# Kernel optimization log

Hardware: AMD Instinct MI355X
Metric: run time of the kernel (lower is better)

## Reference

```python
"""One inference step of a 2-layer hybrid streaming encoder trunk (chunk-causal, CHUNK=64).

Layer 0: short gated convolution mixer (LFM2 style) + SwiGLU FFN.
Layer 1: chunked band attention with clipped relative-position bias (U2 style) + SwiGLU FFN.
Every sub-layer is sandwich-normalised: x = x + RMSNorm_post(f(RMSNorm_pre(x))).

Inputs:
  x_prompt  (BATCH, SEQ, D_MODEL)        first SEQ frames of BATCH new streams (positions 0..SEQ-1)
  x_sample  (DEC_BATCH, DEC_SEQ, D_MODEL) next DEC_SEQ frames of DEC_BATCH running streams (positions PAST_LEN..)
  state_conv (N_CONV_LAYERS, DEC_BATCH, CONV_WIDTH-1, D_MODEL)  last 2 conv-input rows per stream
  cache_k, cache_v (N_ATTN_LAYERS, DEC_BATCH, min(BAND_PAST, PAST_LEN), N_HEADS, HEAD_DIM)
      K/V rows of the newest frames the chunk band can still read
  followed by all weights.

Output tuple:
  y_prompt            (BATCH, SEQ, D_MODEL)
  y_sample            (DEC_BATCH, DEC_SEQ, D_MODEL)
  new_state_conv_p    (N_CONV_LAYERS, BATCH, CONV_WIDTH-1, D_MODEL)   last 2 conv-input rows of the prompt
  new_state_conv_s    (N_CONV_LAYERS, DEC_BATCH, CONV_WIDTH-1, D_MODEL) updated conv buffer of the sample group
  new_cache_k_p, new_cache_v_p (N_ATTN_LAYERS, BATCH, min(BAND_PAST, SEQ), N_HEADS, HEAD_DIM)
  new_cache_k_s, new_cache_v_s (N_ATTN_LAYERS, DEC_BATCH, DEC_SEQ, N_HEADS, HEAD_DIM)  new K/V rows
"""
import jax, jax.numpy as jnp
from jax import lax

D_MODEL = 1024
BATCH = 32
SEQ = 2048
DEPTH = 2
DEC_BATCH = 32
DEC_SEQ = 32
PAST_LEN = 1024

CHUNK = 64
N_MIXERS = 2
N_CONV_LAYERS = (DEPTH + 1) // 2
N_ATTN_LAYERS = DEPTH // 2
CONV_WIDTH = 3
N_HEADS = 16
HEAD_DIM = D_MODEL // N_HEADS
PAST_CHUNKS = 8
BAND_PAST = PAST_CHUNKS * CHUNK
BAND = BAND_PAST + CHUNK
MAX_REL_DIST = 128
D_FF = ((8 * D_MODEL + 3 * 256 - 1) // (3 * 256)) * 256
NORM_EPS = 1e-6
NEG_INF = -1e30


def rmsnorm(x, g):
    xf = x.astype(jnp.float32)
    inv = lax.rsqrt(jnp.mean(xf * xf, axis=-1, keepdims=True) + NORM_EPS)
    return (xf * inv * g.astype(jnp.float32)).astype(x.dtype)


def swiglu_ffn(h, w_gate_up, w_down):
    g, u = jnp.split(h @ w_gate_up, 2, axis=-1)
    return (jax.nn.silu(g) * u) @ w_down


def short_conv_mixer(h, conv_buf, w_in, conv_w, w_out):
    b_gate, c_gate, xh = jnp.split(h @ w_in, 3, axis=-1)
    u = c_gate * xh
    u_ext = jnp.concatenate([conv_buf, u], axis=1)
    T = u.shape[1]
    y = conv_w[0] * u_ext[:, 0:T]
    for tap in range(1, CONV_WIDTH):
        y = y + conv_w[tap] * u_ext[:, tap:tap + T]
    out = (b_gate * y) @ w_out
    return out, u_ext[:, -(CONV_WIDTH - 1):]


def _qkv(h, w_qkv):
    B, T, _ = h.shape
    q, k, v = jnp.split(h @ w_qkv, 3, axis=-1)
    shp = (B, T, N_HEADS, HEAD_DIM)
    return q.reshape(shp), k.reshape(shp), v.reshape(shp)


def _rel_bias(table, q_pos, k_pos):
    rel = jnp.clip(q_pos[:, None] - k_pos[None, :], -MAX_REL_DIST, MAX_REL_DIST) + MAX_REL_DIST
    return table[:, rel].astype(jnp.float32)


def _attend(q, k, v, bias, valid):
    s = jnp.einsum('bqhd,bkhd->bhqk', q, k).astype(jnp.float32) * (HEAD_DIM ** -0.5) + bias
    s = jnp.where(valid, s, NEG_INF)
    p = jax.nn.softmax(s, axis=-1)
    return jnp.einsum('bhqk,bkhd->bqhd', p.astype(v.dtype), v)


def chunk_attention_prompt(h, w_qkv, w_o, table):
    B, S, _ = h.shape
    nc = S // CHUNK
    q, k, v = _qkv(h, w_qkv)
    q_chunks = q.reshape(B, nc, CHUNK, N_HEADS, HEAD_DIM)
    pad = ((0, 0), (BAND_PAST, 0), (0, 0), (0, 0))
    k_pad = jnp.pad(k, pad)
    v_pad = jnp.pad(v, pad)
    band_pos = jnp.arange(BAND)
    bias = _rel_bias(table, jnp.arange(CHUNK) + BAND_PAST, band_pos)

    def one_chunk(c):
        q_c = lax.dynamic_index_in_dim(q_chunks, c, axis=1, keepdims=False)
        k_c = lax.dynamic_slice_in_dim(k_pad, c * CHUNK, BAND, axis=1)
        v_c = lax.dynamic_slice_in_dim(v_pad, c * CHUNK, BAND, axis=1)
        valid = (c * CHUNK - BAND_PAST + band_pos) >= 0
        return _attend(q_c, k_c, v_c, bias, valid)

    o = lax.map(one_chunk, jnp.arange(nc))
    o = jnp.moveaxis(o, 0, 1).reshape(B, S, D_MODEL)
    rows = min(BAND_PAST, S)
    return o @ w_o, k[:, S - rows:], v[:, S - rows:]


def chunk_attention_sample(h, cache_k, cache_v, w_qkv, w_o, table):
    B, T, _ = h.shape
    R = cache_k.shape[1]
    q, k, v = _qkv(h, w_qkv)
    k_all = jnp.concatenate([cache_k, k], axis=1)
    v_all = jnp.concatenate([cache_v, v], axis=1)
    bias = _rel_bias(table, R + jnp.arange(T), jnp.arange(R + T))
    o = _attend(q, k_all, v_all, bias, True).reshape(B, T, D_MODEL)
    return o @ w_o, k, v


def setup_inputs(seed: int = 0) -> dict:
    key = jax.random.key(seed)
    ks = jax.random.split(key, 20)
    f32 = jnp.float32

    def nrm(k, shape, scale):
        return jax.random.normal(k, shape, f32) * scale

    kv_rows = min(BAND_PAST, PAST_LEN)
    d_inv = D_MODEL ** -0.5
    return {
        'x_prompt': nrm(ks[0], (BATCH, SEQ, D_MODEL), 1.0),
        'x_sample': nrm(ks[1], (DEC_BATCH, DEC_SEQ, D_MODEL), 1.0),
        'state_conv': nrm(ks[2], (N_CONV_LAYERS, DEC_BATCH, CONV_WIDTH - 1, D_MODEL), 1.0),
        'cache_k': nrm(ks[3], (N_ATTN_LAYERS, DEC_BATCH, kv_rows, N_HEADS, HEAD_DIM), 1.0),
        'cache_v': nrm(ks[4], (N_ATTN_LAYERS, DEC_BATCH, kv_rows, N_HEADS, HEAD_DIM), 1.0),
        'conv_w_in': nrm(ks[5], (N_CONV_LAYERS, D_MODEL, 3 * D_MODEL), d_inv),
        'conv_kernel': nrm(ks[6], (N_CONV_LAYERS, CONV_WIDTH, D_MODEL), CONV_WIDTH ** -0.5),
        'conv_w_out': nrm(ks[7], (N_CONV_LAYERS, D_MODEL, D_MODEL), d_inv),
        'attn_w_qkv': nrm(ks[8], (N_ATTN_LAYERS, D_MODEL, 3 * D_MODEL), d_inv),
        'attn_w_o': nrm(ks[9], (N_ATTN_LAYERS, D_MODEL, D_MODEL), d_inv),
        'attn_rel_bias': nrm(ks[10], (N_ATTN_LAYERS, N_HEADS, 2 * MAX_REL_DIST + 1), 0.5),
        'norm_mix_pre': 1.0 + nrm(ks[11], (DEPTH, D_MODEL), 0.05),
        'norm_mix_post': 1.0 + nrm(ks[12], (DEPTH, D_MODEL), 0.05),
        'norm_ffn_pre': 1.0 + nrm(ks[13], (DEPTH, D_MODEL), 0.05),
        'norm_ffn_post': 1.0 + nrm(ks[14], (DEPTH, D_MODEL), 0.05),
        'ffn_w_gate_up': nrm(ks[15], (DEPTH, D_MODEL, 2 * D_FF), d_inv),
        'ffn_w_down': nrm(ks[16], (DEPTH, D_FF, D_MODEL), D_FF ** -0.5),
    }


def reference(x_prompt, x_sample, state_conv, cache_k, cache_v, conv_w_in, conv_kernel, conv_w_out,
              attn_w_qkv, attn_w_o, attn_rel_bias, norm_mix_pre, norm_mix_post, norm_ffn_pre,
              norm_ffn_post, ffn_w_gate_up, ffn_w_down):
    xp, xs = x_prompt, x_sample
    conv_p, conv_s, kp_l, vp_l, ks_l, vs_l = [], [], [], [], [], []
    for i in range(DEPTH):
        j = i // N_MIXERS
        hp = rmsnorm(xp, norm_mix_pre[i])
        hs = rmsnorm(xs, norm_mix_pre[i])
        if i % N_MIXERS == 0:
            zero_buf = jnp.zeros((xp.shape[0], CONV_WIDTH - 1, D_MODEL), xp.dtype)
            mp, bp = short_conv_mixer(hp, zero_buf, conv_w_in[j], conv_kernel[j], conv_w_out[j])
            ms, bs = short_conv_mixer(hs, state_conv[j], conv_w_in[j], conv_kernel[j], conv_w_out[j])
            conv_p.append(bp)
            conv_s.append(bs)
        else:
            mp, kp, vp = chunk_attention_prompt(hp, attn_w_qkv[j], attn_w_o[j], attn_rel_bias[j])
            ms, kn, vn = chunk_attention_sample(hs, cache_k[j], cache_v[j], attn_w_qkv[j], attn_w_o[j],
                                                attn_rel_bias[j])
            kp_l.append(kp)
            vp_l.append(vp)
            ks_l.append(kn)
            vs_l.append(vn)
        xp = xp + rmsnorm(mp, norm_mix_post[i])
        xs = xs + rmsnorm(ms, norm_mix_post[i])
        fp = swiglu_ffn(rmsnorm(xp, norm_ffn_pre[i]), ffn_w_gate_up[i], ffn_w_down[i])
        fs = swiglu_ffn(rmsnorm(xs, norm_ffn_pre[i]), ffn_w_gate_up[i], ffn_w_down[i])
        xp = xp + rmsnorm(fp, norm_ffn_post[i])
        xs = xs + rmsnorm(fs, norm_ffn_post[i])
    return (xp, xs, jnp.stack(conv_p), jnp.stack(conv_s), jnp.stack(kp_l), jnp.stack(vp_l),
            jnp.stack(ks_l), jnp.stack(vs_l))
```

## Files before the change

kernel.hip:

```cpp
#include <hip/hip_runtime.h>
#include <hip/hip_cooperative_groups.h>
#include <cstdio>
#include <cstdint>
namespace cg = cooperative_groups;
namespace pg8 {
#define PG8_LAS __attribute__((address_space(3)))
typedef unsigned short bf16_t;
typedef short bf16x8 __attribute__((ext_vector_type(8)));
typedef float f32x4 __attribute__((ext_vector_type(4)));
typedef unsigned u32x4 __attribute__((ext_vector_type(4)));
constexpr int BM = 256, BK = 64, HALF = 128, HTB = HALF * BK * 2  , STAGE_BYTES = 8 * HTB, NXCD = 8, WGM = 8;

__host__ __device__ __forceinline__ int lds_byte(int r, int c) { const int st = (r >> 4) * 2 + (c >> 5), rr = r & 15, cc = c & 31, ob = rr * 64 + cc * 2; return st * 1024 + (ob ^ (((ob >> 9) & 1) << 5)); }
__host__ __device__ __forceinline__ void stage_rc(int b, int& R, int& C) { const int st = b / 1024, sb = b % 1024, swz = sb ^ (((sb >> 9) & 1) << 5); R = (st >> 1) * 16 + swz / 64; C = (st & 1) * 32 + (swz % 64) / 2; }
__host__ __device__ __forceinline__ int perm32(int rho) { const int n = rho >> 4, i = rho & 15; return 8 * (i >> 2) + 4 * n + (i & 3); }

struct Unit { int pm, pn; };
struct Gemm { const bf16_t* A; const bf16_t* Bt; int M, N, K; };

struct StaticOrder {
    int nM, nN, nwg, G, c;
    __host__ __device__ void init(int M, int N, int G_, int c_) { nM = M / BM; nN = N / BM; nwg = nM * nN; G = G_; c = c_; }
    __host__ __device__ bool next(int i, Unit& u) const {
        const long L = (long)i * G + c; if (L >= nwg) return false;
// ... 123 lines not shown
            PG8_LDB(B0, 1, 0); PG8_SCHED; PG8_LDA(At, 1, 0); PG8_STAGE(PG8_SA(0, 1), a2 + hstep, voffA);
            PG8_WAIT_L(8); PG8_BAR; PG8_WAIT_L(0); PG8_MMA(0, 0, At, B0); PG8_BAR; PG8_SCHED;
            PG8_LDB(B1, 1, 1); PG8_STAGE(PG8_SB(1, 0), b3, voffB);
            PG8_BAR; PG8_WAIT_L(0); PG8_MMA(0, 1, At, B1); PG8_BAR;
            PG8_LDA(At, 1, 1); PG8_STAGE(PG8_SA(1, 0), a3, voffA);
            PG8_BAR; PG8_WAIT_L(0); PG8_MMA(1, 0, At, B0); PG8_BAR; PG8_SCHED;
            PG8_STAGE(PG8_SB(1, 1), b3 + hstep, voffB);
            PG8_WAIT_V(6); PG8_BAR; PG8_MMA(1, 1, At, B1); PG8_BAR;
            }
        }
        if constexpr (ALIGN_EPI) { if (wr == 0) PG8_BAR; }
        if constexpr (!Epi::AFTER_DRAIN) { E(acc, cur, wr, wc, fr, fq); S.done(cur); }
        if (!has_next) break;
#pragma unroll
        for (int a = 0; a < 2; ++a)
#pragma unroll
            for (int b = 0; b < 2; ++b)
#pragma unroll
                for (int m = 0; m < 4; ++m)
#pragma unroll
                    for (int n = 0; n < 2; ++n) acc[a][b][m][n] = (f32x4){0.f, 0.f, 0.f, 0.f};
        cur = nxt; cA = nA; cB = nB; ++ui;
        if constexpr (ALIGN_EPI) { if (wr == 1) PG8_BAR; }
    }
    PG8_WAIT_V(0);
    if constexpr (!ALIGN_EPI) { if (wr == 0) PG8_BAR; }
    PG8_BAR;
    if constexpr (Epi::AFTER_DRAIN) { E.fused(acc, cur, wr, wc, fr, fq, lds, wid, lane); S.done(cur); }
#undef PG8_SA
#undef PG8_SB
#undef PG8_STAGE
#undef PG8_LDA
#undef PG8_LDB
#undef PG8_MMA
#undef PG8_WAIT_V
#undef PG8_WAIT_L
#undef PG8_BAR
#undef PG8_SCHED
}
}

#define LAS __attribute__((address_space(3)))
typedef unsigned short bf16_t;
typedef unsigned u32x4 __attribute__((ext_vector_type(4)));
typedef unsigned u32x2 __attribute__((ext_vector_type(2)));
typedef float f32x4 __attribute__((ext_vector_type(4)));
typedef float f32x16 __attribute__((ext_vector_type(16)));
typedef short bf16x8 __attribute__((ext_vector_type(8)));
typedef short s16x4 __attribute__((ext_vector_type(4)));

constexpr int D = 1024, NB = 32, SEQ = 2048, DB = 32, DS = 32, NH = 16, HD = 64, DFF = 2816;
constexpr int MP = NB * SEQ;
constexpr int MS = DB * DS;
constexpr int M = MP + MS;
constexpr int CROWS = 512;
constexpr float EPS = 1e-6f;
constexpr float LOG2E = 1.4426950408889634f;
constexpr float QSCALE = 0.125f * LOG2E;
constexpr int NWAVES = 8;
#ifndef REP_KVOUT
#define REP_KVOUT 1
#endif
#ifndef REP_SAMPLE
#define REP_SAMPLE 1
#endif
#ifndef REP_PROMPT
#define REP_PROMPT 1
#endif

constexpr size_t O_Y = 0;
constexpr size_t O_CONVP = (size_t)M * D;
constexpr size_t O_CONVS = O_CONVP + 65536;
constexpr size_t O_KP = O_CONVS + 65536;
constexpr size_t O_VP = O_KP + (size_t)NB * CROWS * D;
constexpr size_t O_KS = O_VP + (size_t)NB * CROWS * D;
constexpr size_t O_VS = O_KS + (size_t)MS * D;
constexpr size_t O_END = O_VS + (size_t)MS * D;

constexpr size_t MiB = 1u << 20;
constexpr size_t WS_WIN = 0, WS_WOUT = 6 * MiB, WS_WGU0 = 8 * MiB, WS_WGU1 = 19 * MiB, WS_WD0 = 30 * MiB, WS_WD1 = 30 * MiB + 5632 * 1024,
                 WS_WQKV = 41 * MiB, WS_WO = 47 * MiB, WS_KC = 50 * MiB, WS_VC = 82 * MiB, WS_CTL = 120 * MiB;
constexpr size_t WS_XN = 128 * MiB, WS_A = 258 * MiB, WS_B = 388 * MiB, WS_C = 518 * MiB, WS_MO = 648 * MiB, WS_O = 128 * MiB  , WS_XR = 778 * MiB, WS_END = 908 * MiB;

constexpr int LDS_BYTES = 131072 + 8192;

__device__ __forceinline__ float bf2f(unsigned short b) { return __uint_as_float(((unsigned)b) << 16); }
__device__ __forceinline__ float bflo(unsigned w) { return __uint_as_float(w << 16); }
__device__ __forceinline__ float bfhi(unsigned w) { return __uint_as_float(w & 0xffff0000u); }
__device__ __forceinline__ unsigned pk2(float lo, float hi) { return pg8::cvt_pk_bf16(lo, hi); }
__device__ __forceinline__ float wave_sum(float v) {
#pragma unroll
    for (int o = 1; o < 64; o <<= 1) v += __shfl_xor(v, o);
    return v;
}

namespace pg8 {
struct EpiConvIn {
    static constexpr bool PERM = true, AFTER_DRAIN = false;
    bf16_t* Bg; bf16_t* U;
    __device__ __forceinline__ void operator()(const f32x4 (&acc)[2][2][4][2], const Unit& u, int wr, int wc, int fr, int fq) const {
        const int row0 = u.pm * BM + wr * 64 + fr;
        if (u.pn < 4) {
            const int col0 = u.pn * BM + wc * 32 + 8 * fq;
#pragma unroll
            for (int ai = 0; ai < 2; ++ai)
#pragma unroll
                for (int m = 0; m < 4; ++m) { bf16_t* rowp = Bg + (size_t)(row0 + ai * HALF + m * 16) * 1024 + col0;
#pragma unroll
                    for (int bj = 0; bj < 2; ++bj) { const f32x4 v0 = acc[ai][bj][m][0], v1 = acc[ai][bj][m][1];
                        u32x4 w; w.x = cvt_pk_bf16(v0[0], v0[1]); w.y = cvt_pk_bf16(v0[2], v0[3]); w.z = cvt_pk_bf16(v1[0], v1[1]); w.w = cvt_pk_bf16(v1[2], v1[3]);
                        *(u32x4*)(rowp + bj * HALF) = w; } }
        } else {
            const int col0 = (u.pn - 4) * HALF + wc * 32 + 8 * fq;
#pragma unroll
            for (int ai = 0; ai < 2; ++ai)
#pragma unroll
                for (int m = 0; m < 4; ++m) { bf16_t* rowp = U + (size_t)(row0 + ai * HALF + m * 16) * 1024 + col0;
                    const f32x4 v0 = acc[ai][0][m][0] * acc[ai][1][m][0], v1 = acc[ai][0][m][1] * acc[ai][1][m][1];
                    u32x4 w; w.x = cvt_pk_bf16(v0[0], v0[1]); w.y = cvt_pk_bf16(v0[2], v0[3]); w.z = cvt_pk_bf16(v1[0], v1[1]); w.w = cvt_pk_bf16(v1[2], v1[3]);
                    *(u32x4*)(rowp) = w; }
        }
    }
};
struct EpiSwiGLU {
    static constexpr bool PERM = true, AFTER_DRAIN = false;
    bf16_t* H;
    __device__ __forceinline__ float act(float g, float uu) const { return g * uu * __builtin_amdgcn_rcpf(1.0f + __builtin_amdgcn_exp2f(-1.4426950408889634f * g)); }
    __device__ __forceinline__ void operator()(const f32x4 (&acc)[2][2][4][2], const Unit& u, int wr, int wc, int fr, int fq) const {
        const int row0 = u.pm * BM + wr * 64 + fr;
        const int col0 = u.pn * HALF + wc * 32 + 8 * fq;
#pragma unroll
        for (int ai = 0; ai < 2; ++ai)
#pragma unroll
            for (int m = 0; m < 4; ++m) { bf16_t* rowp = H + (size_t)(row0 + ai * HALF + m * 16) * 2816 + col0;
                const f32x4 g0 = acc[ai][0][m][0], g1 = acc[ai][0][m][1], u0 = acc[ai][1][m][0], u1 = acc[ai][1][m][1];
                u32x4 w; w.x = cvt_pk_bf16(act(g0[0], u0[0]), act(g0[1], u0[1])); w.y = cvt_pk_bf16(act(g0[2], u0[2]), act(g0[3], u0[3]));
                w.z = cvt_pk_bf16(act(g1[0], u1[0]), act(g1[1], u1[1])); w.w = cvt_pk_bf16(act(g1[2], u1[2]), act(g1[3], u1[3]));
                *(u32x4*)(rowp) = w; }
    }
};
}

struct Args {
    const float *x_prompt, *x_sample, *state_conv, *cache_k, *cache_v, *conv_w_in, *conv_kernel, *conv_w_out, *attn_w_qkv, *attn_w_o, *attn_rel_bias,
        *norm_mix_pre, *norm_mix_post, *norm_ffn_pre, *norm_ffn_post, *ffn_w_gate_up, *ffn_w_down;
    float* out; unsigned char* ws;
};

template <int MODE> __device__ __forceinline__ int dest_row(int n) {
    if (MODE == 1) { const int hh = n / DFF, rem = n - hh * DFF; return ((rem >> 7) << 8) + (hh << 7) + (rem & 127); }
    if (MODE == 2) { if (n < 1024) return n; const int np = n - 1024, hh = np >> 10, rem = np & 1023; return 1024 + ((rem >> 7) << 8) + (hh << 7) + (rem & 127); }
    return n;
}
template <int MODE> __device__ __forceinline__ void transpose_item(const float* W, int K, int N, bf16_t* WT, LAS float* scr, int item, int lane) {
    const int nblk = N / 32, kb = item / nblk, nb = item % nblk, k0 = 64 * kb, n0 = 32 * nb;
#pragma unroll 8
    for (int i = 0; i < 32; ++i) { const int kk = 2 * i + (lane >> 5); scr[kk * 33 + (lane & 31)] = W[(size_t)(k0 + kk) * N + n0 + (lane & 31)]; }
    asm volatile("s_waitcnt lgkmcnt(0)" ::: "memory");
    const int c = lane & 7; const int drow = dest_row<MODE>(n0);
#pragma unroll
    for (int j = 0; j < 4; ++j) { const int n = (lane >> 3) + 8 * j; const LAS float* s = scr + (8 * c) * 33 + n;
        u32x4 o; o.x = pk2(s[0 * 33], s[1 * 33]); o.y = pk2(s[2 * 33], s[3 * 33]); o.z = pk2(s[4 * 33], s[5 * 33]); o.w = pk2(s[6 * 33], s[7 * 33]);
        *(u32x4*)(WT + (size_t)(drow + n) * K + k0 + 8 * c) = o; }
    asm volatile("s_waitcnt lgkmcnt(0)" ::: "memory");
}

__device__ __forceinline__ void norm_row(const float* xrow, const float* g, bf16_t* orow, int lane) {
// ... 198 lines not shown
    __syncthreads();
    const float cfar = tab[256];
    f32x16 negf;
#pragma unroll
    for (int i = 0; i < 16; ++i) negf[i] = cfar;
    asm volatile("" : "+v"(negf));
    const int qpos = 64 * c + 32 * half + r;
    bool first = true;
    for (int j = j0; j <= j1; ++j) {
        const int bufk = ((j - j0) & 1) * KTILE, bufv = ((j - j0) & 1) * VTILE;
        if (j < j1) { const int nbk = ((j + 1 - j0) & 1) * KTILE, nbv = ((j + 1 - j0) & 1) * VTILE; *(LAS u32x4*)(lds + nbk + kwoff) = kreg; *(LAS u32x4*)(lds + nbv + vwoff) = vreg; ATT_KVOUT(j + 1); }
        if (j + 2 <= j1) { kreg = *(const u32x4*)(kgp + (size_t)(j + 2) * 64 * D); vreg = *(const u32x4*)(vgp + (size_t)(j + 2) * 64 * D); }
        if (j >= c - 8 && j <= c) {
            f32x16 p0, p1;
            bf16x8 ka[4], kb[4];
#pragma unroll
            for (int s = 0; s < 4; ++s) { ka[s] = *(const LAS bf16x8*)(lds + bufk + kroff + 32 * s); kb[s] = *(const LAS bf16x8*)(lds + bufk + kroff + 32 * KROW + 32 * s); }
            if (j <= c - 3) {
                p0 = __builtin_amdgcn_mfma_f32_32x32x16_bf16(ka[0], qf[0], negf, 0, 0, 0);
                p1 = __builtin_amdgcn_mfma_f32_32x32x16_bf16(kb[0], qf[0], negf, 0, 0, 0);
            } else {
                const LAS float* tb = tab + (qpos - 64 * j - 4 * h + 128 - 59);
#pragma unroll
                for (int i = 0; i < 16; ++i) { p0[i] = tb[59 - ((i & 3) + 8 * (i >> 2))] - mrun; p1[i] = tb[59 - 32 - ((i & 3) + 8 * (i >> 2))] - mrun; }
                p0 = __builtin_amdgcn_mfma_f32_32x32x16_bf16(ka[0], qf[0], p0, 0, 0, 0);
                p1 = __builtin_amdgcn_mfma_f32_32x32x16_bf16(kb[0], qf[0], p1, 0, 0, 0);
            }
#pragma unroll
            for (int s = 1; s < 4; ++s) {
                p0 = __builtin_amdgcn_mfma_f32_32x32x16_bf16(ka[s], qf[s], p0, 0, 0, 0);
                p1 = __builtin_amdgcn_mfma_f32_32x32x16_bf16(kb[s], qf[s], p1, 0, 0, 0);
            }
            float ta = max3f(p0[0], p0[1], p1[0]), tb2 = max3f(p0[2], p0[3], p1[1]);
            ta = max3f(ta, p1[2], p1[3]);
#pragma unroll
            for (int i = 4; i < 16; i += 4) { ta = max3f(ta, p0[i], p0[i + 1]); tb2 = max3f(tb2, p0[i + 2], p0[i + 3]); ta = max3f(ta, p1[i], p1[i + 1]); tb2 = max3f(tb2, p1[i + 2], p1[i + 3]); }
            float tm = fmaxf(ta, tb2);
            { auto rr = __builtin_amdgcn_permlane32_swap(__float_as_uint(tm), __float_as_uint(tm), false, false); tm = fmaxf(__uint_as_float(rr[0]), __uint_as_float(rr[1])); }
            if (first || __any(tm > THR)) {
                const float dl = first ? tm : fmaxf(tm, 0.f); mrun += dl;
                const float sc = __builtin_amdgcn_exp2f(-dl); lrun *= sc;
#pragma unroll
                for (int i = 0; i < 16; ++i) { p0[i] -= dl; p1[i] -= dl; o0[i] *= sc; o1[i] *= sc; negf[i] = cfar - mrun; }
                asm volatile("" : "+v"(negf));
                first = false;
            }
            float ps0 = 0.f, ps1 = 0.f;
#pragma unroll
            for (int i = 0; i < 16; ++i) { p0[i] = __builtin_amdgcn_exp2f(p0[i]); p1[i] = __builtin_amdgcn_exp2f(p1[i]); ps0 += p0[i]; ps1 += p1[i]; }
            lrun += ps0 + ps1;
            u32x4 w0, w1, w2, w3;
            w0.x = pk2(p0[0], p0[1]); w0.y = pk2(p0[2], p0[3]); w0.z = pk2(p0[4], p0[5]); w0.w = pk2(p0[6], p0[7]);
            w1.x = pk2(p0[8], p0[9]); w1.y = pk2(p0[10], p0[11]); w1.z = pk2(p0[12], p0[13]); w1.w = pk2(p0[14], p0[15]);
            w2.x = pk2(p1[0], p1[1]); w2.y = pk2(p1[2], p1[3]); w2.z = pk2(p1[4], p1[5]); w2.w = pk2(p1[6], p1[7]);
            w3.x = pk2(p1[8], p1[9]); w3.y = pk2(p1[10], p1[11]); w3.z = pk2(p1[12], p1[13]); w3.w = pk2(p1[14], p1[15]);
            const bf16x8 pf[4] = {__builtin_bit_cast(bf16x8, w0), __builtin_bit_cast(bf16x8, w1), __builtin_bit_cast(bf16x8, w2), __builtin_bit_cast(bf16x8, w3)};
#pragma unroll
            for (int ks = 0; ks < 4; ++ks) {
                const LAS unsigned char* tb = lds + bufv + troff + ks * 16 * 128;
                const s16x4 a_lo = vtr(tb), a_hi = vtr(tb + 8 * 128);
                const LAS unsigned char* tb1 = lds + bufv + (troff ^ 64) + ks * 16 * 128;
                const s16x4 b_lo = vtr(tb1), b_hi = vtr(tb1 + 8 * 128);
                const bf16x8 va = __builtin_shufflevector(a_lo, a_hi, 0, 1, 2, 3, 4, 5, 6, 7), vb = __builtin_shufflevector(b_lo, b_hi, 0, 1, 2, 3, 4, 5, 6, 7);
                o0 = __builtin_amdgcn_mfma_f32_32x32x16_bf16(va, pf[ks], o0, 0, 0, 0);
                o1 = __builtin_amdgcn_mfma_f32_32x32x16_bf16(vb, pf[ks], o1, 0, 0, 0);
            }
        }
        asm volatile("s_waitcnt lgkmcnt(0)\n\ts_barrier" ::: "memory");
    }
    lrun += __shfl_xor(lrun, 32);
    const float inv = 1.0f / lrun;
    bf16_t* orow = Og + (rb + 64 * c + 32 * half + r) * D + hh * HD + 4 * h;
#pragma unroll
    for (int g4 = 0; g4 < 4; ++g4) {
        u32x2 x, y;
        x.x = pk2(o0[4 * g4] * inv, o0[4 * g4 + 1] * inv); x.y = pk2(o0[4 * g4 + 2] * inv, o0[4 * g4 + 3] * inv);
        y.x = pk2(o1[4 * g4] * inv, o1[4 * g4 + 1] * inv); y.y = pk2(o1[4 * g4 + 2] * inv, o1[4 * g4 + 3] * inv);
        *(u32x2*)(orow + 8 * g4) = x; *(u32x2*)(orow + 32 + 8 * g4) = y;
    }
#undef ATT_KVOUT
}
}


__global__ void __launch_bounds__(NWAVES * 64, 2) fwd_kernel(Args a) {
    extern __shared__ __attribute__((aligned(16))) unsigned char lds_raw[];
    cg::grid_group grid = cg::this_grid();
    LAS unsigned char* lds = (LAS unsigned char*)lds_raw;
    const int tid = threadIdx.x, lane = tid & 63, wave = __builtin_amdgcn_readfirstlane(tid >> 6);
    const int G = gridDim.x, gw = blockIdx.x * NWAVES + wave, NGW = G * NWAVES;
    unsigned char* ws = a.ws;
    bf16_t* Win_t = (bf16_t*)(ws + WS_WIN); bf16_t* Wout_t = (bf16_t*)(ws + WS_WOUT);
    bf16_t* Wgu_t0 = (bf16_t*)(ws + WS_WGU0); bf16_t* Wgu_t1 = (bf16_t*)(ws + WS_WGU1);
    bf16_t* Wd_t0 = (bf16_t*)(ws + WS_WD0); bf16_t* Wd_t1 = (bf16_t*)(ws + WS_WD1);
    bf16_t* Wqkv_t = (bf16_t*)(ws + WS_WQKV); bf16_t* Wo_t = (bf16_t*)(ws + WS_WO);
    bf16_t* KC = (bf16_t*)(ws + WS_KC); bf16_t* VC = (bf16_t*)(ws + WS_VC);
    bf16_t* XN = (bf16_t*)(ws + WS_XN); bf16_t* BA = (bf16_t*)(ws + WS_A); bf16_t* BB = (bf16_t*)(ws + WS_B); bf16_t* BC = (bf16_t*)(ws + WS_C);
    bf16_t* MO = (bf16_t*)(ws + WS_MO); bf16_t* OB = (bf16_t*)(ws + WS_O); bf16_t* HB = BA; bf16_t* XR = (bf16_t*)(ws + WS_XR);
    float* Y = a.out + O_Y;
    unsigned* qctr = (unsigned*)(ws + WS_CTL);

    {
        LAS float* scr = (LAS float*)(lds + wave * 16384);
        if (blockIdx.x == 0 && tid == 0) *qctr = 0u;
        constexpr int I_IN = 16 * 96, I_OUT = 16 * 32, I_GU = 16 * 176, I_D = 44 * 32;
        constexpr int NITEMS = 2 * I_IN + 2 * I_OUT + 2 * I_GU + 2 * I_D;
        for (int it = gw; it < NITEMS; it += NGW) {
            int r = it;
            if (r < I_IN) { transpose_item<2>(a.conv_w_in, D, 3 * D, Win_t, scr, r, lane); continue; } r -= I_IN;
            if (r < I_OUT) { transpose_item<0>(a.conv_w_out, D, D, Wout_t, scr, r, lane); continue; } r -= I_OUT;
            if (r < I_GU) { transpose_item<1>(a.ffn_w_gate_up, D, 2 * DFF, Wgu_t0, scr, r, lane); continue; } r -= I_GU;
            if (r < I_GU) { transpose_item<1>(a.ffn_w_gate_up + (size_t)D * 2 * DFF, D, 2 * DFF, Wgu_t1, scr, r, lane); continue; } r -= I_GU;
            if (r < I_D) { transpose_item<0>(a.ffn_w_down, DFF, D, Wd_t0, scr, r, lane); continue; } r -= I_D;
            if (r < I_D) { transpose_item<0>(a.ffn_w_down + (size_t)DFF * D, DFF, D, Wd_t1, scr, r, lane); continue; } r -= I_D;
            if (r < I_IN) { transpose_item<0>(a.attn_w_qkv, D, 3 * D, Wqkv_t, scr, r, lane); continue; } r -= I_IN;
            transpose_item<0>(a.attn_w_o, D, D, Wo_t, scr, r, lane);
        }
        {
            const size_t n8 = (size_t)DB * CROWS * D / 8; const size_t gt = (size_t)blockIdx.x * (NWAVES * 64) + tid, NT = (size_t)G * NWAVES * 64;
            for (size_t i = gt; i < 2 * n8; i += NT) {
                const float* src = i < n8 ? a.cache_k + i * 8 : a.cache_v + (i - n8) * 8; bf16_t* dst = i < n8 ? KC + i * 8 : VC + (i - n8) * 8;
                const f32x4 v0 = *(const f32x4*)src, v1 = *(const f32x4*)(src + 4);
                u32x4 w; w.x = pk2(v0.x, v0.y); w.y = pk2(v0.z, v0.w); w.z = pk2(v1.x, v1.y); w.w = pk2(v1.z, v1.w);
                *(u32x4*)dst = w;
            }
        }
        for (int m = gw; m < M; m += NGW) { const float* xr = m < MP ? a.x_prompt + (size_t)m * D : a.x_sample + (size_t)(m - MP) * D; norm_row(xr, a.norm_mix_pre, XN + (size_t)m * D, lane); }
    }
    grid.sync();
    { pg8::Gemm g{XN, Win_t, M, 3 * D, D}; pg8::StaticOrder S; S.init(M, 3 * D, G, (int)blockIdx.x); pg8::EpiConvIn E{BA, BB};
      pg8::gemm_phase<pg8::EpiConvIn, pg8::StaticOrder, true, true>(lds, g, S, E); }
    grid.sync();
    {
        const f32x4* wp = (const f32x4*)a.conv_kernel + lane;
        f32x4 w0[4], w1[4], w2[4];
#pragma unroll
        for (int j = 0; j < 4; ++j) { w0[j] = wp[64 * j]; w1[j] = wp[256 + 64 * j]; w2[j] = wp[512 + 64 * j]; }
        for (int blk = gw; blk < M / 4; blk += NGW) {
            const int m0 = blk * 4; const bool samp = m0 >= MP; const int t0 = samp ? ((m0 - MP) & 31) : (m0 & 2047); const int b = samp ? ((m0 - MP) >> 5) : (m0 >> 11); const int T = samp ? DS : SEQ;
            const u32x2* up = (const u32x2*)(BB + (size_t)m0 * D) + lane; const u32x2* bp = (const u32x2*)(BA + (size_t)m0 * D) + lane;
            u32x2 ur[6][4], br[4][4];
#pragma unroll
            for (int k = 2; k < 6; ++k)
#pragma unroll
                for (int j = 0; j < 4; ++j) { ur[k][j] = up[(k - 2) * 256 + 64 * j]; br[k - 2][j] = bp[(k - 2) * 256 + 64 * j]; }
            f32x4 h0[4], h1[4];
            if (t0 > 0) {
#pragma unroll
                for (int j = 0; j < 4; ++j) { const u32x2 a0 = up[64 * j - 512], a1 = up[64 * j - 256];
                    h0[j] = (f32x4){bflo(a0.x), bfhi(a0.x), bflo(a0.y), bfhi(a0.y)}; h1[j] = (f32x4){bflo(a1.x), bfhi(a1.x), bflo(a1.y), bfhi(a1.y)}; }
            } else if (samp) {
                const f32x4* st = (const f32x4*)(a.state_conv + (size_t)b * 2 * D) + lane;
#pragma unroll
                for (int j = 0; j < 4; ++j) { h0[j] = st[64 * j]; h1[j] = st[256 + 64 * j]; }
            } else {
#pragma unroll
                for (int j = 0; j < 4; ++j) { h0[j] = (f32x4){0.f, 0.f, 0.f, 0.f}; h1[j] = h0[j]; }
            }
            u32x2* yo = (u32x2*)(BC + (size_t)m0 * D) + lane;
            float* so = (t0 == T - 4) ? a.out + (samp ? O_CONVS : O_CONVP) + (size_t)b * 2 * D : nullptr;
#pragma unroll
            for (int j = 0; j < 4; ++j) {
                f32x4 u2 = h0[j], u1 = h1[j];
#pragma unroll
                for (int k = 0; k < 4; ++k) {
                    const u32x2 uw = ur[k + 2][j]; const f32x4 u0 = (f32x4){bflo(uw.x), bfhi(uw.x), bflo(uw.y), bfhi(uw.y)};
                    const u32x2 bw = br[k][j]; const f32x4 bg = (f32x4){bflo(bw.x), bfhi(bw.x), bflo(bw.y), bfhi(bw.y)};
                    const f32x4 y = bg * (w0[j] * u2 + w1[j] * u1 + w2[j] * u0);
                    u32x2 o; o.x = pk2(y.x, y.y); o.y = pk2(y.z, y.w); yo[k * 256 + 64 * j] = o;
                    if (so && k >= 2) *((f32x4*)(so + (size_t)(k - 2) * D) + lane + 64 * j) = u0;
                    u2 = u1; u1 = u0;
                }
            }
        }
    }
    grid.sync();
    { pg8::Gemm g{BC, Wout_t, M, D, D}; pg8::StaticOrder S; S.init(M, D, G, (int)blockIdx.x); pg8::EpiBf16<0> E{MO, D, nullptr, 0, 0, 1.f};
      pg8::gemm_phase<pg8::EpiBf16<0>, pg8::StaticOrder, true, true>(lds, g, S, E); }
    grid.sync();
    res_pass<0, 0>(a, MO, XR, XN, Y, a.norm_mix_post, a.norm_ffn_pre, gw, NGW, lane);
    grid.sync();
    { pg8::Gemm g{XN, Wgu_t0, M, 2 * DFF, D}; pg8::StaticOrder S; S.init(M, 2 * DFF, G, (int)blockIdx.x); pg8::EpiSwiGLU E{HB};
      pg8::gemm_phase<pg8::EpiSwiGLU, pg8::StaticOrder, true, true>(lds, g, S, E); }
    grid.sync();
    { pg8::Gemm g{HB, Wd_t0, M, D, DFF}; pg8::StaticOrder S; S.init(M, D, G, (int)blockIdx.x); pg8::EpiBf16<0> E{MO, D, nullptr, 0, 0, 1.f};
      pg8::gemm_phase<pg8::EpiBf16<0>, pg8::StaticOrder, true, true>(lds, g, S, E); }
    grid.sync();
    res_pass<1, 0>(a, MO, XR, XN, Y, a.norm_ffn_post, a.norm_mix_pre + D, gw, NGW, lane);
    grid.sync();
    { pg8::Gemm g{XN, Wqkv_t, M, 3 * D, D}; pg8::StaticOrder S; S.init(M, 3 * D, G, (int)blockIdx.x);
      pg8::EpiBf16<0> E{BA, D, nullptr, D, (size_t)(WS_B - WS_A) / 2, QSCALE};
      pg8::gemm_phase<pg8::EpiBf16<0>, pg8::StaticOrder, true, true>(lds, g, S, E); }
    grid.sync();
    {
        constexpr int NGS1 = (DB * NH) / 8, NPU1 = NB * NH * 8, NGS = NGS1 * REP_SAMPLE, NPU = NPU1 * REP_PROMPT;
        LAS unsigned char* vlds = lds + wave * 4096; LAS float* tabw = (LAS float*)(lds + 32768 + wave * 1088);
        volatile LAS int* slot = (volatile LAS int*)(lds + 65536);
        if (tid == 0) *slot = (int)atomicAdd(qctr, 1u);
        __syncthreads();
        int wi = *slot;
        __syncthreads();
        while (wi < NGS + NPU) {
            int nxt = 0;
            if (tid == 0) nxt = (int)atomicAdd(qctr, 1u);
            if (wi < NGS) {
                att::Item it;
                const int si = (wi % NGS1) * 8 + wave, b = si >> 4, hh = si & 15;
                const size_t rb = (size_t)MP + (size_t)b * DS;
                it.q = BA + rb * D + hh * HD; it.o = OB + rb * D + hh * HD;
                it.kc = KC + (size_t)b * CROWS * D + hh * HD; it.vc = VC + (size_t)b * CROWS * D + hh * HD; it.kn = BB + rb * D + hh * HD; it.vn = BC + rb * D + hh * HD; it.nc = CROWS / 32;
                it.kt0 = 0; it.kt1 = CROWS / 32 + 1; it.qpos0 = CROWS; it.head = hh;
                it.kso = (wi < NGS1) ? a.out + O_KS + (size_t)b * DS * D + hh * HD : nullptr; it.vso = a.out + O_VS + (size_t)b * DS * D + hh * HD;
                att::attn_item(it, vlds, tabw, a.attn_rel_bias, lane);
            } else {
                const int u = (wi - NGS) % NPU1, bh = u >> 3, cq = 7 - (u & 7);
                att::attn_unit(bh >> 4, bh & 15, cq, BA, BB, BC, OB, a.out + O_KP, a.out + O_VP, a.attn_rel_bias, lds, tid, lane, wave);
            }
            __syncthreads();
            if (tid == 0) *slot = nxt;
            __syncthreads();
            wi = *slot;
        }
    }
    grid.sync();
    { pg8::Gemm g{OB, Wo_t, M, D, D}; pg8::StaticOrder S; S.init(M, D, G, (int)blockIdx.x); pg8::EpiBf16<0> E{MO, D, nullptr, 0, 0, 1.f};
      pg8::gemm_phase<pg8::EpiBf16<0>, pg8::StaticOrder, true, true>(lds, g, S, E); }
    grid.sync();
    res_pass<1, 0>(a, MO, XR, XN, Y, a.norm_mix_post + D, a.norm_ffn_pre + D, gw, NGW, lane);
    grid.sync();
    { pg8::Gemm g{XN, Wgu_t1, M, 2 * DFF, D}; pg8::StaticOrder S; S.init(M, 2 * DFF, G, (int)blockIdx.x); pg8::EpiSwiGLU E{HB};
      pg8::gemm_phase<pg8::EpiSwiGLU, pg8::StaticOrder, true, true>(lds, g, S, E); }
    grid.sync();
    { pg8::Gemm g{HB, Wd_t1, M, D, DFF}; pg8::StaticOrder S; S.init(M, D, G, (int)blockIdx.x); pg8::EpiBf16<0> E{MO, D, nullptr, 0, 0, 1.f};
      pg8::gemm_phase<pg8::EpiBf16<0>, pg8::StaticOrder, true, true>(lds, g, S, E); }
    grid.sync();
    res_pass<1, 1>(a, MO, XR, XN, Y, a.norm_ffn_post + D, nullptr, gw, NGW, lane);
}

extern "C" void kernel_launch(void* const* d_in, const int* in_sizes, int n_in, void* d_out, int out_size, void* d_ws, size_t ws_size, hipStream_t stream) {
    static int grid = 0;
    if (grid == 0) {
        if (n_in != 17 || (size_t)out_size != O_END || ws_size < WS_END) { fprintf(stderr, "kernel_launch: unexpected shapes n_in %d out %d ws %zu\n", n_in, out_size, ws_size); grid = -1; return; }
        int dev = 0, cus = 0, per_cu = 0;
        hipGetDevice(&dev); hipDeviceGetAttribute(&cus, hipDeviceAttributeMultiprocessorCount, dev);
        if (hipFuncSetAttribute((const void*)fwd_kernel, hipFuncAttributeMaxDynamicSharedMemorySize, LDS_BYTES) != hipSuccess) { fprintf(stderr, "kernel_launch: hipFuncSetAttribute failed\n"); grid = -1; return; }
        if (hipOccupancyMaxActiveBlocksPerMultiprocessor(&per_cu, (const void*)fwd_kernel, NWAVES * 64, LDS_BYTES) != hipSuccess || per_cu < 1) { fprintf(stderr, "kernel_launch: occupancy query says %d\n", per_cu); per_cu = 1; }
        (void)hipGetLastError();
        grid = cus;
    }
    if (grid < 0) return;
    Args a{};
    const float** p = (const float**)&a;
    for (int i = 0; i < 17; ++i) p[i] = (const float*)d_in[i];
    a.out = (float*)d_out; a.ws = (unsigned char*)d_ws;
    void* args[] = {&a};
    hipError_t e = hipLaunchCooperativeKernel((const void*)fwd_kernel, dim3(grid), dim3(NWAVES * 64), args, LDS_BYTES, stream);
    if (e != hipSuccess) fprintf(stderr, "cooperative launch failed: %s (grid %d)\n", hipGetErrorString(e), grid);
}
```

Measured before the change: 4.402 ms.

## Replace cooperative grid.sync with hierarchical per-XCD atomic barrier

Swaps every grid.sync after the first phase for a custom two-level barrier: blocks on the same XCD count into a per-XCD counter, and the last arriver on each XCD joins a global top-level counter before releasing its peers through a generation word. Control words are zeroed with a memset before each launch, and the old in-kernel reset of the work-queue counter is removed. The goal is to cut the latency of the many grid-wide barriers between GEMM, conv, attention and norm phases. In exchange it adds spin-with-timeout logic, an extra memset launch, and depends on correct fences and counts of blocks per XCD.

Measured after the change: 4.194 ms. -4.7%, faster.

```diff
diff --git a/kernel.hip b/kernel.hip
--- a/kernel.hip
+++ b/kernel.hip
@@ -229,7 +229,7 @@
                  WS_WQKV = 41 * MiB, WS_WO = 47 * MiB, WS_KC = 50 * MiB, WS_VC = 82 * MiB, WS_CTL = 120 * MiB;
 constexpr size_t WS_XN = 128 * MiB, WS_A = 258 * MiB, WS_B = 388 * MiB, WS_C = 518 * MiB, WS_MO = 648 * MiB, WS_O = 128 * MiB  , WS_XR = 778 * MiB, WS_END = 908 * MiB;
 
-constexpr int LDS_BYTES = 131072 + 8192;
+constexpr int LDS_BYTES = 131072 + 8192, MISC_OFF = 131072 + 4096, CW_BAR = 4096  , CTL_BYTES = 65536;
 
 __device__ __forceinline__ float bf2f(unsigned short b) { return __uint_as_float(((unsigned)b) << 16); }
 __device__ __forceinline__ float bflo(unsigned w) { return __uint_as_float(w << 16); }
@@ -594,6 +594,74 @@
 }
 }
 
+#define XB_TMO      128
+#define XB_XCNT(j)  (256  + 64 * (j))
+#define XB_XSUB(j)  (1280 + 64 * (j))
+#define XB_XGEN(j)  (2304 + 64 * (j))
+#define XB_TOP      3328
+#define XB_TOPGEN   3392
+#define XCD_BAR_WORDS 3456
+#define XB_SPIN_CAP (1u << 18)
+
+__device__ __forceinline__ unsigned xb_ld(unsigned* p)              { return __hip_atomic_load(p, __ATOMIC_RELAXED, __HIP_MEMORY_SCOPE_AGENT); }
+__device__ __forceinline__ unsigned xb_add(unsigned* p, unsigned v) { return __hip_atomic_fetch_add(p, v, __ATOMIC_RELAXED, __HIP_MEMORY_SCOPE_AGENT); }
+__device__ __forceinline__ unsigned xb_xcc_id() { return (unsigned)__builtin_amdgcn_s_getreg((3 << 11) | 20) & 0xFu; }
+#define XB_SPIN(cond, bar) do { unsigned _sp = 0; while (cond) { __builtin_amdgcn_s_sleep(1); \
+    if ((++_sp & 255u) == 0u) { if (xb_ld(&(bar)[XB_TMO])) break; if (_sp > XB_SPIN_CAP) { atomicAdd(&(bar)[XB_TMO], 1u); break; } } } } while (0)
+
+struct XcdBarrier {
+    unsigned* bar; unsigned x;
+    volatile LAS unsigned* st;
+};
+
+__device__ __forceinline__ XcdBarrier xcd_barrier_post(unsigned* bar, volatile LAS unsigned* st) {
+    XcdBarrier b; b.bar = bar; b.x = xb_xcc_id(); b.st = st;
+    if (threadIdx.x == 0) (void)xb_add(&bar[XB_XCNT(b.x)], 1u);
+    return b;
+}
+__device__ __forceinline__ void xcd_barrier_complete(unsigned* bar, unsigned x, unsigned& nloc, unsigned& nx) {
+    const unsigned G = gridDim.x * gridDim.y * gridDim.z;
+    unsigned sum, cnt, mine, sp = 0u;
+    for (;;) {
+        sum = 0u; cnt = 0u; mine = 0u;
+#pragma unroll
+        for (unsigned j = 0; j < 16; ++j) { const unsigned c = xb_ld(&bar[XB_XCNT(j)]); sum += c; cnt += (c > 0u) ? 1u : 0u; mine = (j == x) ? c : mine; }
+        if (sum == G) break;
+        __builtin_amdgcn_s_sleep(1);
+        if ((++sp & 255u) == 0u) { if (xb_ld(&bar[XB_TMO])) break; if (sp > XB_SPIN_CAP) { atomicAdd(&bar[XB_TMO], 1u); break; } }
+    }
+    nloc = mine > 0u ? mine : 1u; nx = cnt > 0u ? cnt : 1u;
+}
+
+__device__ __forceinline__ void xcd_barrier(const XcdBarrier& b) {
+    asm volatile("s_waitcnt vmcnt(0)" ::: "memory");
+    __syncthreads();
+    if (threadIdx.x == 0) {
+        unsigned* bar = b.bar;
+        __builtin_amdgcn_s_waitcnt(0);
+        unsigned nloc = b.st[0], nx = b.st[1];
+        if (nloc == 0u) { xcd_barrier_complete(bar, b.x, nloc, nx); b.st[0] = nloc; b.st[1] = nx; }
+        const unsigned old = xb_add(&bar[XB_XSUB(b.x)], 1u);
+        const unsigned gen = old / nloc;
+        if (old + 1u == (gen + 1u) * nloc) {
+            __builtin_amdgcn_fence(__ATOMIC_RELEASE, "agent");
+            asm volatile("s_waitcnt vmcnt(0)" ::: "memory");
+            const unsigned og = xb_add(&bar[XB_TOP], 1u);
+            const unsigned tg = og / nx;
+            if (og + 1u == (tg + 1u) * nx) xb_add(&bar[XB_TOPGEN], 1u);
+            else XB_SPIN(xb_ld(&bar[XB_TOPGEN]) == tg, bar);
+            __builtin_amdgcn_fence(__ATOMIC_ACQUIRE, "agent");
+            xb_add(&bar[XB_XGEN(b.x)], 1u);
+            asm volatile("s_waitcnt vmcnt(0)" ::: "memory");
+        } else {
+            XB_SPIN(xb_ld(&bar[XB_XGEN(b.x)]) == gen, bar);
+            __builtin_amdgcn_fence(__ATOMIC_ACQUIRE, "agent");
+            asm volatile("s_waitcnt vmcnt(0)" ::: "memory");
+        }
+    }
+    __syncthreads();
+}
+
 
 __global__ void __launch_bounds__(NWAVES * 64, 2) fwd_kernel(Args a) {
     extern __shared__ __attribute__((aligned(16))) unsigned char lds_raw[];
@@ -611,10 +679,12 @@
     bf16_t* MO = (bf16_t*)(ws + WS_MO); bf16_t* OB = (bf16_t*)(ws + WS_O); bf16_t* HB = BA; bf16_t* XR = (bf16_t*)(ws + WS_XR);
     float* Y = a.out + O_Y;
     unsigned* qctr = (unsigned*)(ws + WS_CTL);
+    { volatile LAS unsigned* st0 = (volatile LAS unsigned*)(lds + MISC_OFF); if (tid < 16) st0[tid] = 0u; }
+    __syncthreads();
+    XcdBarrier bar = xcd_barrier_post((unsigned*)(ws + WS_CTL) + CW_BAR, (volatile LAS unsigned*)(lds + MISC_OFF) + 8);
 
     {
         LAS float* scr = (LAS float*)(lds + wave * 16384);
-        if (blockIdx.x == 0 && tid == 0) *qctr = 0u;
         constexpr int I_IN = 16 * 96, I_OUT = 16 * 32, I_GU = 16 * 176, I_D = 44 * 32;
         constexpr int NITEMS = 2 * I_IN + 2 * I_OUT + 2 * I_GU + 2 * I_D;
         for (int it = gw; it < NITEMS; it += NGW) {
@@ -642,7 +712,7 @@
     grid.sync();
     { pg8::Gemm g{XN, Win_t, M, 3 * D, D}; pg8::StaticOrder S; S.init(M, 3 * D, G, (int)blockIdx.x); pg8::EpiConvIn E{BA, BB};
       pg8::gemm_phase<pg8::EpiConvIn, pg8::StaticOrder, true, true>(lds, g, S, E); }
-    grid.sync();
+    xcd_barrier(bar);
     {
         const f32x4* wp = (const f32x4*)a.conv_kernel + lane;
         f32x4 w0[4], w1[4], w2[4];
@@ -686,24 +756,24 @@
             }
         }
     }
-    grid.sync();
+    xcd_barrier(bar);
     { pg8::Gemm g{BC, Wout_t, M, D, D}; pg8::StaticOrder S; S.init(M, D, G, (int)blockIdx.x); pg8::EpiBf16<0> E{MO, D, nullptr, 0, 0, 1.f};
       pg8::gemm_phase<pg8::EpiBf16<0>, pg8::StaticOrder, true, true>(lds, g, S, E); }
-    grid.sync();
+    xcd_barrier(bar);
     res_pass<0, 0>(a, MO, XR, XN, Y, a.norm_mix_post, a.norm_ffn_pre, gw, NGW, lane);
-    grid.sync();
+    xcd_barrier(bar);
     { pg8::Gemm g{XN, Wgu_t0, M, 2 * DFF, D}; pg8::StaticOrder S; S.init(M, 2 * DFF, G, (int)blockIdx.x); pg8::EpiSwiGLU E{HB};
       pg8::gemm_phase<pg8::EpiSwiGLU, pg8::StaticOrder, true, true>(lds, g, S, E); }
-    grid.sync();
+    xcd_barrier(bar);
     { pg8::Gemm g{HB, Wd_t0, M, D, DFF}; pg8::StaticOrder S; S.init(M, D, G, (int)blockIdx.x); pg8::EpiBf16<0> E{MO, D, nullptr, 0, 0, 1.f};
       pg8::gemm_phase<pg8::EpiBf16<0>, pg8::StaticOrder, true, true>(lds, g, S, E); }
-    grid.sync();
+    xcd_barrier(bar);
     res_pass<1, 0>(a, MO, XR, XN, Y, a.norm_ffn_post, a.norm_mix_pre + D, gw, NGW, lane);
-    grid.sync();
+    xcd_barrier(bar);
     { pg8::Gemm g{XN, Wqkv_t, M, 3 * D, D}; pg8::StaticOrder S; S.init(M, 3 * D, G, (int)blockIdx.x);
       pg8::EpiBf16<0> E{BA, D, nullptr, D, (size_t)(WS_B - WS_A) / 2, QSCALE};
       pg8::gemm_phase<pg8::EpiBf16<0>, pg8::StaticOrder, true, true>(lds, g, S, E); }
-    grid.sync();
+    xcd_barrier(bar);
     {
         constexpr int NGS1 = (DB * NH) / 8, NPU1 = NB * NH * 8, NGS = NGS1 * REP_SAMPLE, NPU = NPU1 * REP_PROMPT;
         LAS unsigned char* vlds = lds + wave * 4096; LAS float* tabw = (LAS float*)(lds + 32768 + wave * 1088);
@@ -734,18 +804,18 @@
             wi = *slot;
         }
     }
-    grid.sync();
+    xcd_barrier(bar);
     { pg8::Gemm g{OB, Wo_t, M, D, D}; pg8::StaticOrder S; S.init(M, D, G, (int)blockIdx.x); pg8::EpiBf16<0> E{MO, D, nullptr, 0, 0, 1.f};
       pg8::gemm_phase<pg8::EpiBf16<0>, pg8::StaticOrder, true, true>(lds, g, S, E); }
-    grid.sync();
+    xcd_barrier(bar);
     res_pass<1, 0>(a, MO, XR, XN, Y, a.norm_mix_post + D, a.norm_ffn_pre + D, gw, NGW, lane);
-    grid.sync();
+    xcd_barrier(bar);
     { pg8::Gemm g{XN, Wgu_t1, M, 2 * DFF, D}; pg8::StaticOrder S; S.init(M, 2 * DFF, G, (int)blockIdx.x); pg8::EpiSwiGLU E{HB};
       pg8::gemm_phase<pg8::EpiSwiGLU, pg8::StaticOrder, true, true>(lds, g, S, E); }
-    grid.sync();
+    xcd_barrier(bar);
     { pg8::Gemm g{HB, Wd_t1, M, D, DFF}; pg8::StaticOrder S; S.init(M, D, G, (int)blockIdx.x); pg8::EpiBf16<0> E{MO, D, nullptr, 0, 0, 1.f};
       pg8::gemm_phase<pg8::EpiBf16<0>, pg8::StaticOrder, true, true>(lds, g, S, E); }
-    grid.sync();
+    xcd_barrier(bar);
     res_pass<1, 1>(a, MO, XR, XN, Y, a.norm_ffn_post + D, nullptr, gw, NGW, lane);
 }
 
@@ -761,6 +831,7 @@
         grid = cus;
     }
     if (grid < 0) return;
+    if (hipMemsetAsync((char*)d_ws + WS_CTL, 0, CTL_BYTES, stream) != hipSuccess) { fprintf(stderr, "kernel_launch: memset failed\n"); return; }
     Args a{};
     const float** p = (const float**)&a;
     for (int i = 0; i < 17; ++i) p[i] = (const float*)d_in[i];
```
